# Performance work log

Measured on AMD Instinct MI355X. Metric: run time of the kernel, lower is better.

The kernel has to match this reference:

```python
"""Hybrid bidirectional encoder trunk with parallel head groups (Hymba-style), run for two request batches.

Each layer:
  h = RMSNorm(x)
  p = h @ W_in  (one combined projection whose columns are partitioned among three mixers)
    mixer A (short gated conv, D/4 channels):   gB * conv3_centred(gC * xA)
    mixer B (differential attention, D/2 width): (softmax(q1 k1^T) - lambda softmax(q2 k2^T)) v, sub-RMSNorm, *(1-lambda_init)
    mixer C (chunked spatial-gating MLP, D/4):   u * (W_s RMSNorm(v) + b) within 128-token chunks, per head group
  x = x + concat(A, B, C) @ W_out
  x = x + relu(RMSNorm(x) @ W_up)^2 @ W_down
Inputs:  x_prompt (BATCH, SEQ, D_MODEL), x_sample (DEC_BATCH, DEC_SEQ, D_MODEL), per-layer weights stacked on a leading DEPTH axis.
Outputs: (y_prompt (BATCH, SEQ, D_MODEL), y_sample (DEC_BATCH, DEC_SEQ, D_MODEL)).
"""
import math
import jax, jax.numpy as jnp
from jax import lax

D_MODEL = 2048
BATCH = 2
SEQ = 4096
DEPTH = 2
DEC_BATCH = 2
DEC_SEQ = 16384

CONV_CH = D_MODEL // 4
CONV_WIDTH = 3
ATT_HD = 64
ATT_VD = 2 * ATT_HD
ATT_WIDTH = D_MODEL // 2
ATT_HEADS = ATT_WIDTH // ATT_VD
ATT_QK = ATT_HEADS * 2 * ATT_HD
ROT_DIM = ATT_HD // 4
ROPE_THETA = 500000.0
Q_BLOCK = 128
MLP_WIDTH = D_MODEL // 4
CHUNK = 128
MLP_HD = 128
MLP_HEADS = MLP_WIDTH // MLP_HD
D_FF = 4 * D_MODEL
EPS = 1e-6
SPLIT_SIZES = (CONV_CH, CONV_CH, CONV_CH, ATT_QK, ATT_QK, ATT_WIDTH, MLP_WIDTH, MLP_WIDTH)
IN_WIDTH = 3 * CONV_CH + 2 * ATT_QK + ATT_WIDTH + 2 * MLP_WIDTH
MIX_WIDTH = CONV_CH + ATT_WIDTH + MLP_WIDTH


def rms_norm(x, g):
    xf = x.astype(jnp.float32)
    y = xf * lax.rsqrt(jnp.mean(xf * xf, axis=-1, keepdims=True) + EPS)
    return (y * g.astype(jnp.float32)).astype(x.dtype)


def rope_tables(s):
    inv = ROPE_THETA ** (-jnp.arange(0, ROT_DIM, 2, dtype=jnp.float32) / ROT_DIM)
    ang = jnp.arange(s, dtype=jnp.float32)[:, None] * inv[None, :]
    return jnp.cos(ang), jnp.sin(ang)


def apply_partial_rope(x, cos, sin):
    half = ROT_DIM // 2
    xf = x.astype(jnp.float32)
    x1 = xf[..., :half]
    x2 = xf[..., half:ROT_DIM]
    c = cos[None, :, None, None, :]
    s = sin[None, :, None, None, :]
    out = jnp.concatenate([x1 * c - x2 * s, x2 * c + x1 * s, xf[..., ROT_DIM:]], axis=-1)
    return out.astype(x.dtype)


def short_conv_mixer(xa, gb, gc, w_conv):
    z = gc * xa
    zp = jnp.pad(z, ((0, 0), (1, 1), (0, 0)))
    conv = w_conv[0] * zp[:, :-2] + w_conv[1] * zp[:, 1:-1] + w_conv[2] * zp[:, 2:]
    return gb * conv


def diff_attention(q, k, v, lam, g_subln, lambda_init):
    b, s = q.shape[0], q.shape[1]
    nb = s // Q_BLOCK
    qb = q.reshape(b, nb, Q_BLOCK, ATT_HEADS, 2, ATT_HD).swapaxes(0, 1)
    scale = ATT_HD ** -0.5

    def block(qblk):
        sc = jnp.einsum('bqhcd,bkhcd->bhcqk', qblk, k).astype(jnp.float32) * scale
        p = jax.nn.softmax(sc, axis=-1)
        a = p[:, :, 0] - lam * p[:, :, 1]
        return jnp.einsum('bhqk,bkhe->bqhe', a.astype(v.dtype), v)

    o = lax.map(block, qb)
    o = o.swapaxes(0, 1).reshape(b, s, ATT_HEADS, ATT_VD)
    o = rms_norm(o, g_subln) * (1.0 - lambda_init)
    return o.reshape(b, s, ATT_WIDTH)


def chunk_spatial_gating(u, v, w_s, b_s, g_v):
    b, s, _ = u.shape
    n = s // CHUNK
    vn = rms_norm(v.reshape(b, n, CHUNK, MLP_HEADS, MLP_HD), g_v)
    mixed = jnp.einsum('hqp,bnphd->bnqhd', w_s, vn) + b_s.T[None, None, :, :, None]
    return u * mixed.reshape(b, s, MLP_WIDTH)


def encoder_layer(x, l, cos, sin, norm1_g, w_in, conv_w, q_norm_g, k_norm_g,
                  lam_q1, lam_k1, lam_q2, lam_k2, subln_g, sgu_norm_g, sgu_w, sgu_b,
                  w_out, norm2_g, w_up, w_down):
    b, s, _ = x.shape
    h = rms_norm(x, norm1_g[l])
    proj = h @ w_in[l]
    points = []
    acc = 0
    for sz in SPLIT_SIZES[:-1]:
        acc += sz
        points.append(acc)
    a_x, a_b, a_c, q, k, v, c_u, c_v = jnp.split(proj, points, axis=-1)

    out_a = short_conv_mixer(a_x, a_b, a_c, conv_w[l])

    q = q.reshape(b, s, ATT_HEADS, 2, ATT_HD)
    k = k.reshape(b, s, ATT_HEADS, 2, ATT_HD)
    v = v.reshape(b, s, ATT_HEADS, ATT_VD)
    q = apply_partial_rope(rms_norm(q, q_norm_g[l]), cos, sin)
    k = apply_partial_rope(rms_norm(k, k_norm_g[l]), cos, sin)
    lambda_init = 0.8 - 0.6 * math.exp(-0.3 * l)
    lam = (jnp.exp(jnp.sum(lam_q1[l].astype(jnp.float32) * lam_k1[l].astype(jnp.float32)))
           - jnp.exp(jnp.sum(lam_q2[l].astype(jnp.float32) * lam_k2[l].astype(jnp.float32)))
           + lambda_init)
    out_b = diff_attention(q, k, v, lam, subln_g[l], lambda_init)

    out_c = chunk_spatial_gating(jax.nn.gelu(c_u), jax.nn.gelu(c_v), sgu_w[l], sgu_b[l], sgu_norm_g[l])

    mixed = jnp.concatenate([out_a, out_b, out_c], axis=-1)
    x = x + mixed @ w_out[l]

    h2 = rms_norm(x, norm2_g[l])
    x = x + jnp.square(jax.nn.relu(h2 @ w_up[l])) @ w_down[l]
    return x


def run_trunk(x, norm1_g, w_in, conv_w, q_norm_g, k_norm_g, lam_q1, lam_k1, lam_q2, lam_k2,
              subln_g, sgu_norm_g, sgu_w, sgu_b, w_out, norm2_g, w_up, w_down):
    cos, sin = rope_tables(x.shape[1])
    for l in range(DEPTH):
        x = encoder_layer(x, l, cos, sin, norm1_g, w_in, conv_w, q_norm_g, k_norm_g,
                          lam_q1, lam_k1, lam_q2, lam_k2, subln_g, sgu_norm_g, sgu_w, sgu_b,
                          w_out, norm2_g, w_up, w_down)
    return x


def setup_inputs(seed: int = 0) -> dict:
    key = jax.random.key(seed)
    ks = jax.random.split(key, 20)
    f32 = jnp.float32

    def nrm(k, shape, scale):
        return jax.random.normal(k, shape, f32) * scale

    def gain(k, shape):
        return 1.0 + 0.02 * jax.random.normal(k, shape, f32)

    return {
        "x_prompt": nrm(ks[0], (BATCH, SEQ, D_MODEL), 1.0),
        "x_sample": nrm(ks[1], (DEC_BATCH, DEC_SEQ, D_MODEL), 1.0),
        "norm1_g": gain(ks[2], (DEPTH, D_MODEL)),
        "w_in": nrm(ks[3], (DEPTH, D_MODEL, IN_WIDTH), D_MODEL ** -0.5),
        "conv_w": nrm(ks[4], (DEPTH, CONV_WIDTH, CONV_CH), CONV_WIDTH ** -0.5),
        "q_norm_g": gain(ks[5], (DEPTH, ATT_HD)),
        "k_norm_g": gain(ks[6], (DEPTH, ATT_HD)),
        "lam_q1": nrm(ks[7], (DEPTH, ATT_HD), 0.1),
        "lam_k1": nrm(ks[8], (DEPTH, ATT_HD), 0.1),
        "lam_q2": nrm(ks[9], (DEPTH, ATT_HD), 0.1),
        "lam_k2": nrm(ks[10], (DEPTH, ATT_HD), 0.1),
        "subln_g": gain(ks[11], (DEPTH, ATT_VD)),
        "sgu_norm_g": gain(ks[12], (DEPTH, MLP_HD)),
        "sgu_w": nrm(ks[13], (DEPTH, MLP_HEADS, CHUNK, CHUNK), CHUNK ** -0.5),
        "sgu_b": 1.0 + nrm(ks[14], (DEPTH, MLP_HEADS, CHUNK), 0.01),
        "w_out": nrm(ks[15], (DEPTH, MIX_WIDTH, D_MODEL), MIX_WIDTH ** -0.5),
        "norm2_g": gain(ks[16], (DEPTH, D_MODEL)),
        "w_up": nrm(ks[17], (DEPTH, D_MODEL, D_FF), D_MODEL ** -0.5),
        "w_down": nrm(ks[18], (DEPTH, D_FF, D_MODEL), D_FF ** -0.5),
    }


def reference(x_prompt, x_sample, norm1_g, w_in, conv_w, q_norm_g, k_norm_g, lam_q1, lam_k1,
              lam_q2, lam_k2, subln_g, sgu_norm_g, sgu_w, sgu_b, w_out, norm2_g, w_up, w_down):
    y_prompt = run_trunk(x_prompt, norm1_g, w_in, conv_w, q_norm_g, k_norm_g, lam_q1, lam_k1,
                         lam_q2, lam_k2, subln_g, sgu_norm_g, sgu_w, sgu_b, w_out, norm2_g,
                         w_up, w_down)
    y_sample = run_trunk(x_sample, norm1_g, w_in, conv_w, q_norm_g, k_norm_g, lam_q1, lam_k1,
                         lam_q2, lam_k2, subln_g, sgu_norm_g, sgu_w, sgu_b, w_out, norm2_g,
                         w_up, w_down)
    return (y_prompt, y_sample)
```

## Files before the change

kernel.hip:

```cpp
#include <hip/hip_runtime.h>
#include <hip/hip_cooperative_groups.h>
#include <hip/hip_bf16.h>
#include <cstdio>
#include <cstdint>
namespace cg = cooperative_groups;
namespace pg8 {
#define PG8_LAS __attribute__((address_space(3)))
typedef unsigned short bf16_t;
typedef short bf16x8 __attribute__((ext_vector_type(8)));
typedef float f32x4 __attribute__((ext_vector_type(4)));
typedef unsigned u32x4 __attribute__((ext_vector_type(4)));
constexpr int BM = 256, BK = 64, HALF = 128, HTB = HALF * BK * 2  , STAGE_BYTES = 8 * HTB, NXCD = 8, WGM = 8;

__host__ __device__ __forceinline__ int lds_byte(int r, int c) { const int st = (r >> 4) * 2 + (c >> 5), rr = r & 15, cc = c & 31, ob = rr * 64 + cc * 2; return st * 1024 + (ob ^ (((ob >> 9) & 1) << 5)); }
__host__ __device__ __forceinline__ void stage_rc(int b, int& R, int& C) { const int st = b / 1024, sb = b % 1024, swz = sb ^ (((sb >> 9) & 1) << 5); R = (st >> 1) * 16 + swz / 64; C = (st & 1) * 32 + (swz % 64) / 2; }
__host__ __device__ __forceinline__ int perm32(int rho) { const int n = rho >> 4, i = rho & 15; return 8 * (i >> 2) + 4 * n + (i & 3); }

struct Unit { int pm, pn; };
struct Gemm { const bf16_t* A; const bf16_t* Bt; int M, N, K, lda, ldb; };

struct StaticOrder {
    int nM, nN, nwg, G, c;
    __host__ __device__ void init(int M, int N, int G_, int c_) { nM = M / BM; nN = N / BM; nwg = nM * nN; G = G_; c = c_; }
    __host__ __device__ bool next(int i, Unit& u) const {
        const long L = (long)i * G + c; if (L >= nwg) return false;
        int wgid = (int)L; { const int q = nwg / NXCD, r = nwg % NXCD, xcd = wgid % NXCD, off = wgid / NXCD; wgid = (xcd < r ? xcd * (q + 1) : r * (q + 1) + (xcd - r) * q) + off; }
        const int nig = WGM * nN, gid = wgid / nig, fm = gid * WGM, gsz = (nM - fm) < WGM ? (nM - fm) : WGM;
        u.pm = fm + ((wgid % nig) % gsz); u.pn = (wgid % nig) / gsz; return true;
    }
    __device__ __forceinline__ void a_ready(const Unit&) const {}
    __device__ __forceinline__ void done(const Unit&) const {}
};

__device__ __forceinline__ unsigned cvt_pk_bf16(float lo, float hi) { unsigned r; asm volatile("v_cvt_pk_bf16_f32 %0, %1, %2" : "=v"(r) : "v"(lo), "v"(hi)); return r; }
typedef float f32x2 __attribute__((ext_vector_type(2)));
typedef unsigned u32x2 __attribute__((ext_vector_type(2)));
template <int ACT> struct EpiBf16 {
    static constexpr bool PERM = true, AFTER_DRAIN = false;
    bf16_t* O; int ldc;
    __device__ __forceinline__ void operator()(const f32x4 (&acc)[2][2][4][2], const Unit& u, int wr, int wc, int fr, int fq) const {
        const int row0 = u.pm * BM + wr * 64 + fr; const int col0 = u.pn * BM + wc * 32 + 8 * fq;
#pragma unroll
        for (int ai = 0; ai < 2; ++ai)
#pragma unroll
            for (int m = 0; m < 4; ++m) { bf16_t* rowp = O + (size_t)(row0 + ai * HALF + m * 16) * ldc + col0;
#pragma unroll
                for (int bj = 0; bj < 2; ++bj) { f32x4 v0 = acc[ai][bj][m][0], v1 = acc[ai][bj][m][1];
                    if (ACT == 2) {
#pragma unroll
                        for (int e = 0; e < 4; ++e) { float a = fmaxf(v0[e], 0.f), b = fmaxf(v1[e], 0.f); v0[e] = a * a; v1[e] = b * b; } }
                    u32x4 w; w.x = cvt_pk_bf16(v0[0], v0[1]); w.y = cvt_pk_bf16(v0[2], v0[3]); w.z = cvt_pk_bf16(v1[0], v1[1]); w.w = cvt_pk_bf16(v1[2], v1[3]);
                    *(u32x4*)(rowp + bj * HALF) = w; } }
    }
};
struct EpiResF32 {
    static constexpr bool PERM = false, AFTER_DRAIN = false;
    const float* res_lo; const float* res_hi; int split_pm; float* out; int ldc;
    __device__ __forceinline__ void operator()(const f32x4 (&acc)[2][2][4][2], const Unit& u, int wr, int wc, int fr, int fq) const {
        const float* rbase = (u.pm < split_pm) ? res_lo : (res_hi - (size_t)split_pm * BM * ldc);
        const int col0 = u.pn * BM + wc * 32 + 4 * fq;
#pragma unroll
        for (int ai = 0; ai < 2; ++ai)
#pragma unroll
            for (int m = 0; m < 4; ++m) { const size_t off = (size_t)(u.pm * BM + ai * HALF + wr * 64 + m * 16 + fr) * ldc + col0;
#pragma unroll
                for (int bj = 0; bj < 2; ++bj)
#pragma unroll
                    for (int n = 0; n < 2; ++n) { const f32x4 bs = *(const f32x4*)(rbase + off + bj * HALF + n * 16); *(f32x4*)(out + off + bj * HALF + n * 16) = bs + acc[ai][bj][m][n]; }
                if (m == 3) asm volatile("" ::: "memory"); }
    }
};
template <class Epi, class Sched, bool ALIGN_EPI = false, bool SP2 = false>
__device__ __forceinline__ void gemm_phase(PG8_LAS unsigned char* lds, const Gemm g, const Sched& S, const Epi& E) {
    int tid = threadIdx.x; asm volatile("" : "+v"(tid));
    const int wid = __builtin_amdgcn_readfirstlane(tid >> 6), lane = tid & 63, wr = wid >> 2, wc = wid & 3, fr = lane & 15, fq = lane >> 4;
    const int K = g.K, nt = K / BK;
    unsigned voffA[2], voffB[2];
#pragma unroll
    for (int i = 0; i < 2; ++i) { int R, C; stage_rc(tid * 16 + i * 8192, R, C); const int Rb = Epi::PERM ? ((R & ~31) + perm32(R & 31)) : R;
        voffA[i] = (unsigned)(R * g.lda + C) * 2u; voffB[i] = (unsigned)(Rb * g.ldb + C) * 2u; }
    const size_t kstep = (size_t)(BK * 2);
    const size_t hstepA = (size_t)HALF * g.lda * 2, hstepB = (size_t)HALF * g.ldb * 2;
    const size_t tstepA = 2 * hstepA, tstepB = 2 * hstepB;
    const unsigned ldsw = (unsigned)wid * 1024u;
    const int aoff = lds_byte(wr * 64 + fr, fq * 8), boff = lds_byte(wc * 32 + fr, fq * 8);
#define PG8_SA(b, h) (((b) * 2 + (h)) * HTB)
#define PG8_SB(b, h) ((4 + (b) * 2 + (h)) * HTB)
#define PG8_STAGE(bufoff, gbase, voff) do { _Pragma("unroll") for (int _i = 0; _i < 2; ++_i) \
        __builtin_amdgcn_global_load_lds((const unsigned*)((const char*)(gbase) + (voff)[_i]), (PG8_LAS unsigned*)(lds + (bufoff) + ldsw + _i * 8192), 16, 0, 0); } while (0)
#define PG8_LDA(dst, b, h) do { _Pragma("unroll") for (int m = 0; m < 4; ++m) _Pragma("unroll") for (int k = 0; k < 2; ++k) dst[m][k] = *(const PG8_LAS bf16x8*)(lds + PG8_SA(b, h) + aoff + m * 2048 + k * 1024); } while (0)
#define PG8_LDB(dst, b, h) do { _Pragma("unroll") for (int n = 0; n < 2; ++n) _Pragma("unroll") for (int k = 0; k < 2; ++k) dst[n][k] = *(const PG8_LAS bf16x8*)(lds + PG8_SB(b, h) + boff + n * 2048 + k * 1024); } while (0)
#define PG8_MMA(ai, bj, At, Bt) do { __builtin_amdgcn_s_setprio(1); _Pragma("unroll") for (int m = 0; m < 4; ++m) _Pragma("unroll") for (int n = 0; n < 2; ++n) _Pragma("unroll") for (int k = 0; k < 2; ++k) \
        acc[ai][bj][m][n] = __builtin_amdgcn_mfma_f32_16x16x32_bf16(Bt[n][k], At[m][k], acc[ai][bj][m][n], 0, 0, 0); __builtin_amdgcn_s_setprio(0); } while (0)
#define PG8_WAIT_V(n) asm volatile("s_waitcnt vmcnt(" #n ")" ::: "memory")
#define PG8_WAIT_L(n) asm volatile("s_waitcnt lgkmcnt(" #n ")" ::: "memory")
#define PG8_BAR __builtin_amdgcn_s_barrier()
#define PG8_SCHED __builtin_amdgcn_sched_barrier(0)
    Unit cur, nxt; int ui = 0;
    if (!S.next(0, cur)) return;
    f32x4 acc[2][2][4][2];
#pragma unroll
    for (int a = 0; a < 2; ++a)
#pragma unroll
        for (int b = 0; b < 2; ++b)
#pragma unroll
            for (int m = 0; m < 4; ++m)
#pragma unroll
                for (int n = 0; n < 2; ++n) acc[a][b][m][n] = (f32x4){0.f, 0.f, 0.f, 0.f};
    bf16x8 At[4][2], B0[2][2], B1[2][2];
    const char* cA = (const char*)g.A + (size_t)cur.pm * tstepA; const char* cB = (const char*)g.Bt + (size_t)cur.pn * tstepB;
    S.a_ready(cur);
    if constexpr (SP2) {
        PG8_STAGE(PG8_SB(0, 0), cB, voffB); PG8_STAGE(PG8_SB(0, 1), cB + hstepB, voffB); PG8_STAGE(PG8_SA(0, 0), cA, voffA); PG8_STAGE(PG8_SA(0, 1), cA + hstepA, voffA);
        if (wr == 1) PG8_BAR;
        PG8_WAIT_V(2); PG8_BAR;
        PG8_STAGE(PG8_SB(1, 0), cB + kstep, voffB); PG8_STAGE(PG8_SA(1, 0), cA + kstep, voffA); PG8_STAGE(PG8_SB(1, 1), cB + hstepB + kstep, voffB);
        PG8_WAIT_V(6); PG8_BAR;
    } else {
        PG8_STAGE(PG8_SB(0, 0), cB, voffB); PG8_STAGE(PG8_SA(0, 0), cA, voffA); PG8_STAGE(PG8_SB(0, 1), cB + hstepB, voffB); PG8_STAGE(PG8_SA(0, 1), cA + hstepA, voffA);
        if (wr == 1) PG8_BAR;
        PG8_WAIT_V(4); PG8_BAR;
        PG8_STAGE(PG8_SB(1, 0), cB + kstep, voffB); PG8_STAGE(PG8_SA(1, 0), cA + kstep, voffA); PG8_STAGE(PG8_SB(1, 1), cB + hstepB + kstep, voffB);
        PG8_WAIT_V(6); PG8_BAR;
    }
    for (;;) {
        const bool has_next = S.next(ui + 1, nxt);
        const char* nA = has_next ? (const char*)g.A + (size_t)nxt.pm * tstepA : cA; const char* nB = has_next ? (const char*)g.Bt + (size_t)nxt.pn * tstepB : cB;
        for (int t = 0; t < nt; t += 2) {
            const bool last = (t == nt - 2);
            const char* a1 = cA + (size_t)(t + 1) * kstep;
            const char* a2 = last ? nA : cA + (size_t)(t + 2) * kstep; const char* b2 = last ? nB : cB + (size_t)(t + 2) * kstep;
            const char* a3 = a2 + kstep; const char* b3 = b2 + kstep;
            if (last && has_next) S.a_ready(nxt);
            if constexpr (SP2) {
            PG8_LDB(B0, 0, 0); PG8_LDB(B1, 0, 1); PG8_SCHED; PG8_LDA(At, 0, 0); PG8_STAGE(PG8_SA(1, 1), a1 + hstepA, voffA);
            PG8_WAIT_V(8); PG8_WAIT_L(0); PG8_BAR; PG8_MMA(0, 0, At, B0); PG8_MMA(0, 1, At, B1); PG8_BAR; PG8_SCHED;
            PG8_LDA(At, 0, 1); PG8_STAGE(PG8_SB(0, 0), b2, voffB); PG8_STAGE(PG8_SB(0, 1), b2 + hstepB, voffB); PG8_STAGE(PG8_SA(0, 0), a2, voffA);
            PG8_WAIT_V(8); PG8_WAIT_L(0); PG8_BAR; PG8_MMA(1, 0, At, B0); PG8_MMA(1, 1, At, B1); PG8_BAR; PG8_SCHED;
            PG8_LDB(B0, 1, 0); PG8_LDB(B1, 1, 1); PG8_SCHED; PG8_LDA(At, 1, 0); PG8_STAGE(PG8_SA(0, 1), a2 + hstepA, voffA);
            PG8_WAIT_V(8); PG8_WAIT_L(0); PG8_BAR; PG8_MMA(0, 0, At, B0); PG8_MMA(0, 1, At, B1); PG8_BAR; PG8_SCHED;
            PG8_LDA(At, 1, 1); PG8_STAGE(PG8_SB(1, 0), b3, voffB); PG8_STAGE(PG8_SB(1, 1), b3 + hstepB, voffB); PG8_STAGE(PG8_SA(1, 0), a3, voffA);
            PG8_WAIT_V(8); PG8_WAIT_L(0); PG8_BAR; PG8_MMA(1, 0, At, B0); PG8_MMA(1, 1, At, B1); PG8_BAR; PG8_SCHED;
            } else {
            PG8_LDB(B0, 0, 0); PG8_SCHED; PG8_LDA(At, 0, 0); PG8_STAGE(PG8_SA(1, 1), a1 + hstepA, voffA);
            PG8_WAIT_L(8); PG8_BAR; PG8_WAIT_L(0); PG8_MMA(0, 0, At, B0); PG8_BAR; PG8_SCHED;
            PG8_LDB(B1, 0, 1); PG8_STAGE(PG8_SB(0, 0), b2, voffB);
            PG8_BAR; PG8_WAIT_L(0); PG8_MMA(0, 1, At, B1); PG8_BAR;
            PG8_LDA(At, 0, 1); PG8_STAGE(PG8_SA(0, 0), a2, voffA);
            PG8_BAR; PG8_WAIT_L(0); PG8_MMA(1, 0, At, B0); PG8_BAR; PG8_SCHED;
            PG8_STAGE(PG8_SB(0, 1), b2 + hstepB, voffB);
            PG8_WAIT_V(6); PG8_BAR; PG8_MMA(1, 1, At, B1); PG8_BAR;
// ... 16 lines not shown
            for (int b = 0; b < 2; ++b)
#pragma unroll
                for (int m = 0; m < 4; ++m)
#pragma unroll
                    for (int n = 0; n < 2; ++n) acc[a][b][m][n] = (f32x4){0.f, 0.f, 0.f, 0.f};
        cur = nxt; cA = nA; cB = nB; ++ui;
        if constexpr (ALIGN_EPI) { if (wr == 1) PG8_BAR; }
    }
    PG8_WAIT_V(0);
    if constexpr (!ALIGN_EPI) { if (wr == 0) PG8_BAR; }
    PG8_BAR;
    if constexpr (Epi::AFTER_DRAIN) { E.fused(acc, cur, wr, wc, fr, fq, lds, wid, lane); S.done(cur); }
#undef PG8_SA
#undef PG8_SB
#undef PG8_STAGE
#undef PG8_LDA
#undef PG8_LDB
#undef PG8_MMA
#undef PG8_WAIT_V
#undef PG8_WAIT_L
#undef PG8_BAR
#undef PG8_SCHED
}
}

#ifndef PROBE_REP_ATT
#define PROBE_REP_ATT 1
#endif
#ifndef PROBE_REP_UP
#define PROBE_REP_UP 1
#endif
#ifndef PROBE_XSYNC
#define PROBE_XSYNC 0
#endif
#ifndef PROBE_REP_MISC
#define PROBE_REP_MISC 1
#endif
#ifndef PROBE_REP_WIN
#define PROBE_REP_WIN 1
#endif
#ifndef PHM
#define PHM 127
#endif
#ifndef MK_SINGLE
#define MK_SINGLE 1
#endif
constexpr int DM = 2048, MP = 8192, M_ALL = 40960, SEQ_P = 4096, SEQ_S = 16384, INW = 5632, DFF = 8192, NLAYER = 2;
constexpr int OFF_AX = 0, OFF_AB = 512, OFF_AC = 1024, OFF_Q = 1536, OFF_K = 2560, OFF_V = 3584, OFF_CU = 4608, OFF_CV = 5120;
constexpr int MIX_A = 0, MIX_B = 512, MIX_C = 1536;
constexpr float EPS = 1e-6f;
constexpr float C2 = 0.18033688011112042f;
constexpr size_t MiB = 1u << 20;
constexpr int LDH = DFF + 128;
constexpr size_t WS_WT = 1 * MiB, WT_LAYER = 96 * MiB, WT_IN = 0, WT_OUT = 22 * MiB, WT_UP = 30 * MiB, WT_DN = 62 * MiB;
constexpr size_t WS_XN = 194 * MiB, WS_H = 356 * MiB, WS_PROJ = 356 * MiB, WS_MIX = 796 * MiB, WS_END = 1008 * MiB;
static_assert(WT_DN + (size_t)DM * LDH * 2 <= WT_LAYER && WS_WT + 2 * WT_LAYER <= WS_XN && WS_XN + (size_t)M_ALL * DM * 2 <= WS_H && WS_PROJ + (size_t)M_ALL * INW * 2 <= WS_MIX && WS_MIX + (size_t)M_ALL * DM * 2 <= WS_END && WS_H + (size_t)M_ALL * LDH * 2 <= WS_END, "ws map");
constexpr int NWAVES = 8, LDS_BYTES = 147456;

typedef unsigned short bf16;
typedef unsigned v4u __attribute__((ext_vector_type(4)));
typedef unsigned v2u __attribute__((ext_vector_type(2)));
typedef float f32x4 __attribute__((ext_vector_type(4)));
#define DI __device__ __forceinline__

DI unsigned pk2(float lo, float hi) { return pg8::cvt_pk_bf16(lo, hi); }
DI float bflo(unsigned u) { return __uint_as_float(u << 16); }
DI float bfhi(unsigned u) { return __uint_as_float(u & 0xffff0000u); }
DI float wave_sum(float v) {
#pragma unroll
    for (int o = 1; o < 64; o <<= 1) v += __shfl_xor(v, o);
    return v;
}
DI float wave_max(float v) {
#pragma unroll
    for (int o = 1; o < 64; o <<= 1) v = fmaxf(v, __shfl_xor(v, o));
    return v;
}
DI float gelu_tanh(float x) {
    const float z = x * (0.7978845608028654f + 0.035677408136300125f * x * x);
    const float e = __builtin_amdgcn_exp2f(-2.8853900817779268f * z);
    return x * __builtin_amdgcn_rcpf(1.0f + e);
}

DI void transpose_item(const float* W, int K, int N, bf16* WT, int ldt, float* scr, int item, int lane) {
    const int nblk = N / 32, kb = item / nblk, nb = item % nblk, k0 = 64 * kb, n0 = 32 * nb;
#pragma unroll 32
    for (int i = 0; i < 32; ++i) { const int kk = 2 * i + (lane >> 5); scr[kk * 33 + (lane & 31)] = W[(size_t)(k0 + kk) * N + n0 + (lane & 31)]; }
    asm volatile("s_waitcnt lgkmcnt(0)" ::: "memory");
    const int c = lane & 7;
#pragma unroll
    for (int j = 0; j < 4; ++j) { const int n = (lane >> 3) + 8 * j; const float* s = scr + (8 * c) * 33 + n;
        v4u o; o.x = pk2(s[0 * 33], s[1 * 33]); o.y = pk2(s[2 * 33], s[3 * 33]); o.z = pk2(s[4 * 33], s[5 * 33]); o.w = pk2(s[6 * 33], s[7 * 33]);
        *(v4u*)(WT + (size_t)(n0 + n) * ldt + k0 + 8 * c) = o; }
    asm volatile("s_waitcnt lgkmcnt(0)" ::: "memory");
}
DI void norm_row(const float* xrow, const float* g, bf16* orow, int lane) {
    const f32x4* xr = (const f32x4*)xrow + lane; const f32x4* gr = (const f32x4*)g + lane;
    f32x4 v[8]; float s = 0.f;
#pragma unroll
    for (int j = 0; j < 8; ++j) { v[j] = xr[64 * j]; s += (v[j].x * v[j].x + v[j].y * v[j].y) + (v[j].z * v[j].z + v[j].w * v[j].w); }
    const float rstd = 1.0f / sqrtf(wave_sum(s) * (1.f / DM) + EPS);
    v2u* o8 = (v2u*)orow + lane;
#pragma unroll
    for (int j = 0; j < 8; ++j) { const f32x4 gg = gr[64 * j]; v2u w; w.x = pk2(v[j].x * rstd * gg.x, v[j].y * rstd * gg.y); w.y = pk2(v[j].z * rstd * gg.z, v[j].w * rstd * gg.w); o8[64 * j] = w; }
}

__constant__ double ROPE_INV[8] = {1.0, 0.19392274474868576, 0.03760603093086393, 0.007292664737217109, 0.001414213562373095, 0.0002742481756762073, 5.318295896944988e-05, 1.031338537721246e-05};
DI void qk_row(bf16* P, int row, int pos, const float* qg, const float* kg, int lane) {
    bf16* p = P + (size_t)row * INW + OFF_Q + lane * 32;
    v4u raw[4];
#pragma unroll
    for (int i = 0; i < 4; ++i) raw[i] = *(const v4u*)(p + 8 * i);
    float x[32];
#pragma unroll
    for (int i = 0; i < 4; ++i) { x[8 * i + 0] = bflo(raw[i].x); x[8 * i + 1] = bfhi(raw[i].x); x[8 * i + 2] = bflo(raw[i].y); x[8 * i + 3] = bfhi(raw[i].y);
        x[8 * i + 4] = bflo(raw[i].z); x[8 * i + 5] = bfhi(raw[i].z); x[8 * i + 6] = bflo(raw[i].w); x[8 * i + 7] = bfhi(raw[i].w); }
    float ss = 0.f;
#pragma unroll
    for (int i = 0; i < 32; ++i) ss += x[i] * x[i];
    ss += __shfl_xor(ss, 1);
    const float rstd = 1.0f / sqrtf(ss * (1.f / 64.f) + EPS);
    const bool isq = lane < 32; const int half = lane & 1;
    const float* g = (isq ? qg : kg) + half * 32;
#pragma unroll
    for (int i = 0; i < 8; ++i) { const f32x4 gg = *(const f32x4*)(g + 4 * i); x[4 * i] *= rstd * gg.x; x[4 * i + 1] *= rstd * gg.y; x[4 * i + 2] *= rstd * gg.z; x[4 * i + 3] *= rstd * gg.w; }
    const double t = (double)pos * ROPE_INV[lane & 7] * 0.15915494309189535;
    const float fr = (float)(t - rint(t));
    const float cs = __builtin_amdgcn_cosf(fr), sn = __builtin_amdgcn_sinf(fr);
#pragma unroll
    for (int i = 0; i < 8; ++i) { const float c = __shfl(cs, i), s = __shfl(sn, i);
        if (half == 0) { const float a = x[i], b = x[i + 8]; x[i] = a * c - b * s; x[i + 8] = b * c + a * s; } }
    const float sc = isq ? C2 : 1.0f;
#pragma unroll
    for (int i = 0; i < 4; ++i) { v4u w; w.x = pk2(x[8 * i] * sc, x[8 * i + 1] * sc); w.y = pk2(x[8 * i + 2] * sc, x[8 * i + 3] * sc); w.z = pk2(x[8 * i + 4] * sc, x[8 * i + 5] * sc); w.w = pk2(x[8 * i + 6] * sc, x[8 * i + 7] * sc);
        *(v4u*)(p + 8 * i) = w; }
}
DI void unpack8(const v4u r, float* x) { x[0] = bflo(r.x); x[1] = bfhi(r.x); x[2] = bflo(r.y); x[3] = bfhi(r.y); x[4] = bflo(r.z); x[5] = bfhi(r.z); x[6] = bflo(r.w); x[7] = bfhi(r.w); }
DI void conv_row(const bf16* P, bf16* MIX, int row, int pos, int S, const float* cw, int lane) {
    const bf16* p = P + (size_t)row * INW + lane * 8;
    const v4u z4 = {0u, 0u, 0u, 0u};
    const v4u xa0 = *(const v4u*)(p + OFF_AX), gc0 = *(const v4u*)(p + OFF_AC), gb0 = *(const v4u*)(p + OFF_AB);
    const v4u xam = pos > 0 ? *(const v4u*)(p - INW + OFF_AX) : z4, gcm = pos > 0 ? *(const v4u*)(p - INW + OFF_AC) : z4;
    const v4u xap = pos < S - 1 ? *(const v4u*)(p + INW + OFF_AX) : z4, gcp = pos < S - 1 ? *(const v4u*)(p + INW + OFF_AC) : z4;
    float a0[8], c0[8], b0[8], am[8], cm[8], ap[8], cp[8];
    unpack8(xa0, a0); unpack8(gc0, c0); unpack8(gb0, b0); unpack8(xam, am); unpack8(gcm, cm); unpack8(xap, ap); unpack8(gcp, cp);
    float w0[8], w1[8], w2[8];
#pragma unroll
    for (int i = 0; i < 2; ++i) { const f32x4 a = *(const f32x4*)(cw + lane * 8 + 4 * i), b = *(const f32x4*)(cw + 512 + lane * 8 + 4 * i), c = *(const f32x4*)(cw + 1024 + lane * 8 + 4 * i);
        w0[4 * i] = a.x; w0[4 * i + 1] = a.y; w0[4 * i + 2] = a.z; w0[4 * i + 3] = a.w; w1[4 * i] = b.x; w1[4 * i + 1] = b.y; w1[4 * i + 2] = b.z; w1[4 * i + 3] = b.w;
        w2[4 * i] = c.x; w2[4 * i + 1] = c.y; w2[4 * i + 2] = c.z; w2[4 * i + 3] = c.w; }
    float o[8];
#pragma unroll
    for (int j = 0; j < 8; ++j) o[j] = b0[j] * (w0[j] * (cm[j] * am[j]) + w1[j] * (c0[j] * a0[j]) + w2[j] * (cp[j] * ap[j]));
    v4u w; w.x = pk2(o[0], o[1]); w.y = pk2(o[2], o[3]); w.z = pk2(o[4], o[5]); w.w = pk2(o[6], o[7]);
    *(v4u*)(MIX + (size_t)row * DM + MIX_A + lane * 8) = w;
}

namespace att {
using bf16x8 = __attribute__((ext_vector_type(8))) short;
using s16x4  = __attribute__((ext_vector_type(4))) short;
using f32x16 = __attribute__((ext_vector_type(16))) float;
using u32x4  = __attribute__((ext_vector_type(4))) unsigned;
constexpr int KVBLK = 64;
constexpr int SHM_V = 16384, SHM_K = 16384, SCR_OFF = 98304;
#define KSWZ(row, colB) ((row) * 256 + ((colB) ^ (((row) & 7) << 4)))
#define SBAR() __builtin_amdgcn_sched_barrier(0)
DI int crow(int r, int hi) { return (r & 3) + 8 * (r >> 2) + 4 * hi; }
DI unsigned cvtpk(float lo, float hi) { unsigned r; asm volatile("v_cvt_pk_bf16_f32 %0, %1, %2" : "=v"(r) : "v"(lo), "v"(hi)); return r; }
DI int v_st(int k, int c) { const int kk = (k & ~0xC) | ((k & 4) << 1) | ((k & 8) >> 1); return ((kk >> 3) * 4 + (c >> 5)) * 512 + ((kk & 7) * 32 + (c & 31)) * 2; }
DI int v_rd_base(int lane) { return ((lane & 3) << 3) | (((lane >> 2) & 3) << 6) | (((lane >> 4) & 1) << 5) | (((lane >> 5) & 1) << 8); }
constexpr int v_rd_off(int d0, int ks, int half) { return d0 * 512 + ks * 4096 + half * 2048; }
template <int OFF> DI s16x4 tr_read(int vb) { s16x4 r; asm volatile("ds_read_b64_tr_b16 %0, %1 offset:%2" : "=&v"(r) : "v"(vb), "i"(OFF) : "memory"); return r; }
template <int D0> DI void pv_one(f32x16& od, int vb, bf16x8 pa0, bf16x8 pa1, bf16x8 pa2, bf16x8 pa3) {
  const s16x4 l0 = tr_read<v_rd_off(D0, 0, 0)>(vb), h0 = tr_read<v_rd_off(D0, 0, 1)>(vb), l1 = tr_read<v_rd_off(D0, 1, 0)>(vb), h1 = tr_read<v_rd_off(D0, 1, 1)>(vb);
  const s16x4 l2 = tr_read<v_rd_off(D0, 2, 0)>(vb), h2 = tr_read<v_rd_off(D0, 2, 1)>(vb), l3 = tr_read<v_rd_off(D0, 3, 0)>(vb), h3 = tr_read<v_rd_off(D0, 3, 1)>(vb);
  asm volatile("s_waitcnt lgkmcnt(0)" ::: "memory"); SBAR();
#define PK(L, H) (bf16x8){L[0], L[1], L[2], L[3], H[0], H[1], H[2], H[3]}
  od = __builtin_amdgcn_mfma_f32_32x32x16_bf16(pa0, PK(l0, h0), od, 0, 0, 0);
  od = __builtin_amdgcn_mfma_f32_32x32x16_bf16(pa1, PK(l1, h1), od, 0, 0, 0);
  od = __builtin_amdgcn_mfma_f32_32x32x16_bf16(pa2, PK(l2, h2), od, 0, 0, 0);
  od = __builtin_amdgcn_mfma_f32_32x32x16_bf16(pa3, PK(l3, h3), od, 0, 0, 0);
#undef PK
}
DI void pv_d0(f32x16* o, int vb, bf16x8 pa0, bf16x8 pa1, bf16x8 pa2, bf16x8 pa3) {
  pv_one<0>(o[0], vb, pa0, pa1, pa2, pa3); pv_one<1>(o[1], vb, pa0, pa1, pa2, pa3); pv_one<2>(o[2], vb, pa0, pa1, pa2, pa3); pv_one<3>(o[3], vb, pa0, pa1, pa2, pa3);
}
template <bool SHIFT> DI void qkt(f32x16& p0, f32x16& p1, const char* Ks, const bf16x8* qr, int r32, int hi, int c, float negmb) {
// ... 170 lines not shown
        f32x16 acc = {};
#pragma unroll
        for (int ks = 0; ks < 8; ++ks) { const bf16x8 b = *reinterpret_cast<const bf16x8*>(vnT + (32 * db + r32) * 136 + 16 * ks + 8 * hi);
            acc = __builtin_amdgcn_mfma_f32_32x32x16_bf16(a[ks], b, acc, 0, 0, 0); }
        const int d = 32 * db + r32;
#pragma unroll
        for (int i = 0; i < 16; ++i) { const int q = 32 * qb + att::crow(i, hi); const size_t tok = (size_t)chunk * 128 + q;
            const float uval = gelu_tanh(__uint_as_float((unsigned)P[tok * INW + OFF_CU + hd * 128 + d] << 16));
            MIX[tok * DM + MIX_C + hd * 128 + d] = (bf16)(pk2(uval * (acc[i] + bs[q]), 0.f) & 0xffffu); }
    }
    __syncthreads();
}

#define LAS __attribute__((address_space(3)))
#define XB_TMO      128
#define XB_XCNT(j)  (256  + 64 * (j))
#define XB_XSUB(j)  (1280 + 64 * (j))
#define XB_XGEN(j)  (2304 + 64 * (j))
#define XB_TOP      3328
#define XB_TOPGEN   3392
#define XCD_BAR_WORDS 3456
#define XB_SPIN_CAP (1u << 18)

__device__ __forceinline__ unsigned xb_ld(unsigned* p)              { return __hip_atomic_load(p, __ATOMIC_RELAXED, __HIP_MEMORY_SCOPE_AGENT); }
__device__ __forceinline__ unsigned xb_add(unsigned* p, unsigned v) { return __hip_atomic_fetch_add(p, v, __ATOMIC_RELAXED, __HIP_MEMORY_SCOPE_AGENT); }
__device__ __forceinline__ unsigned xb_xcc_id() { return (unsigned)__builtin_amdgcn_s_getreg((3 << 11) | 20) & 0xFu; }
#define XB_SPIN(cond, bar) do { unsigned _sp = 0; while (cond) { __builtin_amdgcn_s_sleep(1); \
    if ((++_sp & 255u) == 0u) { if (xb_ld(&(bar)[XB_TMO])) break; if (_sp > XB_SPIN_CAP) { atomicAdd(&(bar)[XB_TMO], 1u); break; } } } } while (0)

struct XcdBarrier {
    unsigned* bar; unsigned x;
    volatile LAS unsigned* st;
};

__device__ __forceinline__ XcdBarrier xcd_barrier_post(unsigned* bar, volatile LAS unsigned* st) {
    XcdBarrier b; b.bar = bar; b.x = xb_xcc_id(); b.st = st;
    if (threadIdx.x == 0) (void)xb_add(&bar[XB_XCNT(b.x)], 1u);
    return b;
}
__device__ __forceinline__ void xcd_barrier_complete(unsigned* bar, unsigned x, unsigned& nloc, unsigned& nx) {
    const unsigned G = gridDim.x * gridDim.y * gridDim.z;
    unsigned sum, cnt, mine, sp = 0u;
    for (;;) {
        sum = 0u; cnt = 0u; mine = 0u;
#pragma unroll
        for (unsigned j = 0; j < 16; ++j) { const unsigned c = xb_ld(&bar[XB_XCNT(j)]); sum += c; cnt += (c > 0u) ? 1u : 0u; mine = (j == x) ? c : mine; }
        if (sum == G) break;
        __builtin_amdgcn_s_sleep(1);
        if ((++sp & 255u) == 0u) { if (xb_ld(&bar[XB_TMO])) break; if (sp > XB_SPIN_CAP) { atomicAdd(&bar[XB_TMO], 1u); break; } }
    }
    nloc = mine > 0u ? mine : 1u; nx = cnt > 0u ? cnt : 1u;
}

__device__ __forceinline__ void xcd_barrier(const XcdBarrier& b) {
    asm volatile("s_waitcnt vmcnt(0)" ::: "memory");
    __syncthreads();
    if (threadIdx.x == 0) {
        unsigned* bar = b.bar;
        __builtin_amdgcn_s_waitcnt(0);
        unsigned nloc = b.st[0], nx = b.st[1];
        if (nloc == 0u) { xcd_barrier_complete(bar, b.x, nloc, nx); b.st[0] = nloc; b.st[1] = nx; }
        const unsigned old = xb_add(&bar[XB_XSUB(b.x)], 1u);
        const unsigned gen = old / nloc;
        if (old + 1u == (gen + 1u) * nloc) {
            __builtin_amdgcn_fence(__ATOMIC_RELEASE, "agent");
            asm volatile("s_waitcnt vmcnt(0)" ::: "memory");
            const unsigned og = xb_add(&bar[XB_TOP], 1u);
            const unsigned tg = og / nx;
            if (og + 1u == (tg + 1u) * nx) xb_add(&bar[XB_TOPGEN], 1u);
            else XB_SPIN(xb_ld(&bar[XB_TOPGEN]) == tg, bar);
            __builtin_amdgcn_fence(__ATOMIC_ACQUIRE, "agent");
            xb_add(&bar[XB_XGEN(b.x)], 1u);
            asm volatile("s_waitcnt vmcnt(0)" ::: "memory");
        } else {
            XB_SPIN(xb_ld(&bar[XB_XGEN(b.x)]) == gen, bar);
            __builtin_amdgcn_fence(__ATOMIC_ACQUIRE, "agent");
            asm volatile("s_waitcnt vmcnt(0)" ::: "memory");
        }
    }
    __syncthreads();
}

struct Args { const float* in[19]; float* out; unsigned char* ws; int ph_lo, ph_hi; };
constexpr int N_PHASES = 1 + 8 * NLAYER - 1;

__global__ void __launch_bounds__(NWAVES * 64, 2) mk_fwd(Args args) {
    extern __shared__ __attribute__((aligned(16))) unsigned char lds[];
    cg::grid_group grid = cg::this_grid();
    const int G = gridDim.x; const int bx = blockIdx.x; const int vcu = (G % 8 == 0) ? (bx % 8) * (G / 8) + bx / 8 : bx;
    const int NGW = G * NWAVES;
    unsigned char* ws = args.ws;
    const float* xp = args.in[0]; const float* xs = args.in[1];
    float* out = args.out;
    bf16* XN = (bf16*)(ws + WS_XN); bf16* PROJ = (bf16*)(ws + WS_PROJ); bf16* MIX = (bf16*)(ws + WS_MIX); bf16* HB = (bf16*)(ws + WS_H);

    volatile LAS unsigned* MISC = (volatile LAS unsigned*)((LAS unsigned char*)lds + 131072 + 320);
    if (threadIdx.x < 32) MISC[threadIdx.x] = 0u;
    __syncthreads();
    const XcdBarrier bar = xcd_barrier_post((unsigned*)ws, MISC + 8);
    for (int ph = args.ph_lo; ph < args.ph_hi; ++ph) {
        int tid = threadIdx.x; asm volatile("" : "+v"(tid));
        const int lane = tid & 63, wave = __builtin_amdgcn_readfirstlane(tid >> 6), gw = vcu * NWAVES + wave;
        const int l = (ph - 1) >> 3, k = (ph == 0) ? -1 : ((ph - 1) & 7);
        const unsigned char* wl = ws + WS_WT + (size_t)(l < 0 ? 0 : l) * WT_LAYER;
        if (ph == 0) {
#if PHM & 1
            for (int rep = 0; rep < PROBE_REP_MISC; ++rep) {
            float* scr = (float*)(lds + wave * 16384);
            constexpr int I_IN = 32 * 176, I_OUT = 32 * 64, I_UP = 32 * 256, I_DN = 128 * 64, I_L = I_IN + I_OUT + I_UP + I_DN;
            for (int it = gw; it < NLAYER * I_L; it += NGW) {
                const int ll = it / I_L; int r = it % I_L; unsigned char* wb = ws + WS_WT + (size_t)ll * WT_LAYER;
                if (r < I_IN) { transpose_item(args.in[3] + (size_t)ll * DM * INW, DM, INW, (bf16*)(wb + WT_IN), DM, scr, r, lane); continue; } r -= I_IN;
                if (r < I_OUT) { transpose_item(args.in[15] + (size_t)ll * DM * DM, DM, DM, (bf16*)(wb + WT_OUT), DM, scr, r, lane); continue; } r -= I_OUT;
                if (r < I_UP) { transpose_item(args.in[17] + (size_t)ll * DM * DFF, DM, DFF, (bf16*)(wb + WT_UP), DM, scr, r, lane); continue; } r -= I_UP;
                transpose_item(args.in[18] + (size_t)ll * DFF * DM, DFF, DM, (bf16*)(wb + WT_DN), LDH, scr, r, lane);
            }
            for (int m = gw; m < M_ALL; m += NGW) norm_row(m < MP ? xp + (size_t)m * DM : xs + (size_t)(m - MP) * DM, args.in[2], XN + (size_t)m * DM, lane);
            }
#endif
        } else if (k == 0) {
#if PHM & 2
            pg8::Gemm g{XN, (const bf16*)(wl + WT_IN), M_ALL, INW, DM, DM, DM}; pg8::StaticOrder S; S.init(M_ALL, INW, G, bx);
            pg8::EpiBf16<0> E{PROJ, INW};
            for (int rep = 0; rep < PROBE_REP_WIN; ++rep)
            pg8::gemm_phase<pg8::EpiBf16<0>, pg8::StaticOrder, true, true>((PG8_LAS unsigned char*)lds, g, S, E);
#endif
        } else if (k == 1) {
#if PHM & 4
            const float* qg = args.in[5] + l * 64; const float* kg = args.in[6] + l * 64; const float* cw = args.in[4] + l * 1536;
            for (int m = gw; m < M_ALL; m += NGW) {
                const int pos = m < MP ? (m & (SEQ_P - 1)) : ((m - MP) & (SEQ_S - 1)); const int S = m < MP ? SEQ_P : SEQ_S;
                qk_row(PROJ, m, pos, qg, kg, lane);
                conv_row(PROJ, MIX, m, pos, S, cw, lane);
            }
            for (int u = vcu; u < (M_ALL / 128) * 4; u += G) { const int chunk = u >> 2, hd = u & 3;
                sgu_unit(PROJ, MIX, chunk, hd, args.in[13] + ((size_t)l * 4 + hd) * 128 * 128, args.in[14] + (l * 4 + hd) * 128, args.in[12] + l * 128, (char*)lds); }
#endif
        } else if (k == 2) {
#if PHM & 8
            const float linit = (l == 0) ? 0.2f : 0.35550906759096934f;
            const float s1 = wave_sum(args.in[7][l * 64 + lane] * args.in[8][l * 64 + lane]), s2 = wave_sum(args.in[9][l * 64 + lane] * args.in[10][l * 64 + lane]);
            const float lam = __uint_as_float(__builtin_amdgcn_readfirstlane(__float_as_uint(expf(s1) - expf(s2) + linit)));
            const float gq = wave_max(fabsf(args.in[5][l * 64 + lane])), gk = wave_max(fabsf(args.in[6][l * 64 + lane]));
            const float negmb = __uint_as_float(__builtin_amdgcn_readfirstlane(__float_as_uint(-(C2 * 64.0f * gq * gk))));
            for (int rep = 0; rep < PROBE_REP_ATT; ++rep)
            for (int t = vcu; t < 2560; t += G) {
                int pair, qb, seq, seqrow0;
                if (t < 2048) { const int i = t >> 8, v = t & 255; const int idx = (v >> 5) * 256 + i * 32 + (v & 31); pair = idx >> 7; qb = idx & 127; seq = SEQ_S; seqrow0 = MP + (pair >> 3) * SEQ_S; }
                else { const int t2 = t - 2048, i = t2 >> 8, v = t2 & 255; pair = 2 * (v >> 5) + i; qb = v & 31; seq = SEQ_P; seqrow0 = (pair >> 3) * SEQ_P; }
                const int h = pair & 7; const size_t row0 = (size_t)seqrow0 + (size_t)qb * 128;
                if (negmb >= -64.0f)
                att::attn_unit<false>(PROJ + row0 * INW + OFF_Q + h * 128, PROJ + (size_t)seqrow0 * INW + OFF_K + h * 128, PROJ + (size_t)seqrow0 * INW + OFF_V + h * 128,
                               MIX + row0 * DM + MIX_B + h * 128, seq, (char*)lds, 0.f, lam, args.in[11] + l * 128, 1.0f - linit);
                else
                att::attn_unit<true>(PROJ + row0 * INW + OFF_Q + h * 128, PROJ + (size_t)seqrow0 * INW + OFF_K + h * 128, PROJ + (size_t)seqrow0 * INW + OFF_V + h * 128,
                               MIX + row0 * DM + MIX_B + h * 128, seq, (char*)lds, negmb, lam, args.in[11] + l * 128, 1.0f - linit);
            }
#endif
        } else if (k == 3 || k == 6) {
#if PHM & 16
            pg8::Gemm g; if (k == 3) g = pg8::Gemm{MIX, (const bf16*)(wl + WT_OUT), M_ALL, DM, DM, DM, DM}; else g = pg8::Gemm{HB, (const bf16*)(wl + WT_DN), M_ALL, DM, DFF, LDH, LDH};
            pg8::StaticOrder S; S.init(M_ALL, DM, G, bx);
            pg8::EpiResF32 E; if (k == 3 && l == 0) E = pg8::EpiResF32{xp, xs, MP / 256, out, DM}; else E = pg8::EpiResF32{out, out, 0, out, DM};
            pg8::gemm_phase<pg8::EpiResF32, pg8::StaticOrder, true, true>((PG8_LAS unsigned char*)lds, g, S, E);
#endif
        } else if (k == 4 || k == 7) {
#if PHM & 32
            const float* gn = (k == 4) ? args.in[16] + l * DM : args.in[2] + (l + 1) * DM;
            for (int rep = 0; rep < PROBE_REP_MISC; ++rep)
            for (int m = gw; m < M_ALL; m += NGW) norm_row(out + (size_t)m * DM, gn, XN + (size_t)m * DM, lane);
#endif
        } else {
#if PHM & 64
            pg8::Gemm g{XN, (const bf16*)(wl + WT_UP), M_ALL, DFF, DM, DM, DM}; pg8::StaticOrder S; S.init(M_ALL, DFF, G, bx);
            pg8::EpiBf16<2> E{HB, LDH};
            for (int rep = 0; rep < PROBE_REP_UP; ++rep)
            pg8::gemm_phase<pg8::EpiBf16<2>, pg8::StaticOrder, true, true>((PG8_LAS unsigned char*)lds, g, S, E);
#endif
        }
        if (ph + 1 < args.ph_hi) { if (ph == args.ph_lo) grid.sync(); else xcd_barrier(bar); }
    }
}

extern "C" void kernel_launch(void* const* d_in, const int* in_sizes, int n_in, void* d_out, int out_size, void* d_ws, size_t ws_size, hipStream_t stream) {
    static int grid = 0;
    if (grid == 0) {
        if (n_in != 19 || out_size != M_ALL * DM || ws_size < WS_END) { fprintf(stderr, "kernel_launch: unexpected shapes: n_in %d out %d ws %zu (need %zu)\n", n_in, out_size, ws_size, (size_t)WS_END); grid = -1; return; }
        int dev = 0, cus = 0, per_cu = 0;
        if (hipGetDevice(&dev) != hipSuccess || hipDeviceGetAttribute(&cus, hipDeviceAttributeMultiprocessorCount, dev) != hipSuccess) { fprintf(stderr, "kernel_launch: device query failed\n"); grid = -1; return; }
        if (hipFuncSetAttribute((const void*)mk_fwd, hipFuncAttributeMaxDynamicSharedMemorySize, LDS_BYTES) != hipSuccess) { fprintf(stderr, "kernel_launch: hipFuncSetAttribute failed\n"); grid = -1; return; }
        if (hipOccupancyMaxActiveBlocksPerMultiprocessor(&per_cu, (const void*)mk_fwd, NWAVES * 64, LDS_BYTES) != hipSuccess || per_cu < 1) { fprintf(stderr, "kernel_launch: occupancy query gave %d\n", per_cu); per_cu = 1; }
        (void)hipGetLastError();
        grid = cus * 1;
        fprintf(stderr, "kernel_launch: grid %d (cus %d, per_cu %d)\n", grid, cus, per_cu);
    }
    if (grid < 0) return;
    if (hipMemsetAsync(d_ws, 0, 65536, stream) != hipSuccess) { fprintf(stderr, "kernel_launch: memset failed\n"); return; }
    Args a{};
    for (int i = 0; i < 19; ++i) a.in[i] = (const float*)d_in[i];
    a.out = (float*)d_out; a.ws = (unsigned char*)d_ws;
#if MK_SINGLE
    a.ph_lo = 0; a.ph_hi = N_PHASES;
    { void* kargs[] = {&a}; hipError_t e = hipLaunchCooperativeKernel((const void*)mk_fwd, dim3(grid), dim3(NWAVES * 64), kargs, LDS_BYTES, stream);
      if (e != hipSuccess) fprintf(stderr, "kernel_launch: cooperative launch failed: %s\n", hipGetErrorString(e)); }
#else
    for (int ph = 0; ph < N_PHASES; ++ph) { a.ph_lo = ph; a.ph_hi = ph + 1; void* kargs[] = {&a};
        hipError_t e = hipLaunchCooperativeKernel((const void*)mk_fwd, dim3(grid), dim3(NWAVES * 64), kargs, LDS_BYTES, stream);
        if (e != hipSuccess) { fprintf(stderr, "kernel_launch: cooperative launch %d failed: %s\n", ph, hipGetErrorString(e)); break; } }
#endif
}
```

Baseline: 14.72 ms.

## Fuse RMSNorm into GEMM epilogues via weight-folded gains and row sum-of-squares

The two standalone RMSNorm phases per layer are removed. Norm gains are folded into the transposed W_in and W_up weights. The residual GEMM epilogue now writes a bf16 copy of x and atomically accumulates per-row sums of squares, and the following GEMM epilogue rescales each row by its rsqrt. This cuts two grid-wide phases and barriers per layer plus their extra passes over the activations, at the cost of float atomics and normalising after a bf16 matmul of unnormalised x, which could shift numerics.

```diff
diff --git a/kernel.hip b/kernel.hip
--- a/kernel.hip
+++ b/kernel.hip
@@ -37,15 +37,21 @@
 typedef unsigned u32x2 __attribute__((ext_vector_type(2)));
 template <int ACT> struct EpiBf16 {
     static constexpr bool PERM = true, AFTER_DRAIN = false;
-    bf16_t* O; int ldc;
+    bf16_t* O; int ldc; const float* rowss;
     __device__ __forceinline__ void operator()(const f32x4 (&acc)[2][2][4][2], const Unit& u, int wr, int wc, int fr, int fq) const {
         const int row0 = u.pm * BM + wr * 64 + fr; const int col0 = u.pn * BM + wc * 32 + 8 * fq;
+        float rs[2][4];
 #pragma unroll
         for (int ai = 0; ai < 2; ++ai)
 #pragma unroll
+            for (int m = 0; m < 4; ++m) rs[ai][m] = rowss[row0 + ai * HALF + m * 16];
+#pragma unroll
+        for (int ai = 0; ai < 2; ++ai)
+#pragma unroll
             for (int m = 0; m < 4; ++m) { bf16_t* rowp = O + (size_t)(row0 + ai * HALF + m * 16) * ldc + col0;
-#pragma unroll
-                for (int bj = 0; bj < 2; ++bj) { f32x4 v0 = acc[ai][bj][m][0], v1 = acc[ai][bj][m][1];
+                const float sc = 1.0f / sqrtf(rs[ai][m] * (1.0f / 2048.0f) + 1e-6f);
+#pragma unroll
+                for (int bj = 0; bj < 2; ++bj) { f32x4 v0 = acc[ai][bj][m][0] * sc, v1 = acc[ai][bj][m][1] * sc;
                     if (ACT == 2) {
 #pragma unroll
                         for (int e = 0; e < 4; ++e) { float a = fmaxf(v0[e], 0.f), b = fmaxf(v1[e], 0.f); v0[e] = a * a; v1[e] = b * b; } }
@@ -54,19 +60,24 @@
     }
 };
 struct EpiResF32 {
-    static constexpr bool PERM = false, AFTER_DRAIN = false;
-    const float* res_lo; const float* res_hi; int split_pm; float* out; int ldc;
+    static constexpr bool PERM = true, AFTER_DRAIN = false;
+    const float* res_lo; const float* res_hi; int split_pm; float* out; int ldc; bf16_t* xb; int ldx; float* rowss;
     __device__ __forceinline__ void operator()(const f32x4 (&acc)[2][2][4][2], const Unit& u, int wr, int wc, int fr, int fq) const {
         const float* rbase = (u.pm < split_pm) ? res_lo : (res_hi - (size_t)split_pm * BM * ldc);
-        const int col0 = u.pn * BM + wc * 32 + 4 * fq;
+        const int col0 = u.pn * BM + wc * 32 + 8 * fq;
 #pragma unroll
         for (int ai = 0; ai < 2; ++ai)
 #pragma unroll
-            for (int m = 0; m < 4; ++m) { const size_t off = (size_t)(u.pm * BM + ai * HALF + wr * 64 + m * 16 + fr) * ldc + col0;
-#pragma unroll
-                for (int bj = 0; bj < 2; ++bj)
-#pragma unroll
-                    for (int n = 0; n < 2; ++n) { const f32x4 bs = *(const f32x4*)(rbase + off + bj * HALF + n * 16); *(f32x4*)(out + off + bj * HALF + n * 16) = bs + acc[ai][bj][m][n]; }
+            for (int m = 0; m < 4; ++m) { const int row = u.pm * BM + ai * HALF + wr * 64 + m * 16 + fr; const size_t off = (size_t)row * ldc + col0; float ss = 0.f;
+#pragma unroll
+                for (int bj = 0; bj < 2; ++bj) {
+                    const f32x4 v0 = *(const f32x4*)(rbase + off + bj * HALF) + acc[ai][bj][m][0], v1 = *(const f32x4*)(rbase + off + bj * HALF + 4) + acc[ai][bj][m][1];
+                    *(f32x4*)(out + off + bj * HALF) = v0; *(f32x4*)(out + off + bj * HALF + 4) = v1;
+                    if (xb) { u32x4 w; w.x = cvt_pk_bf16(v0[0], v0[1]); w.y = cvt_pk_bf16(v0[2], v0[3]); w.z = cvt_pk_bf16(v1[0], v1[1]); w.w = cvt_pk_bf16(v1[2], v1[3]);
+                        *(u32x4*)(xb + (size_t)row * ldx + col0 + bj * HALF) = w;
+                        ss += (v0[0] * v0[0] + v0[1] * v0[1]) + (v0[2] * v0[2] + v0[3] * v0[3]) + (v1[0] * v1[0] + v1[1] * v1[1]) + (v1[2] * v1[2] + v1[3] * v1[3]); } }
+                if (xb) { ss += __shfl_xor(ss, 16); ss += __shfl_xor(ss, 32);
+                    if (fq == 0) __hip_atomic_fetch_add(rowss + row, ss, __ATOMIC_RELAXED, __HIP_MEMORY_SCOPE_AGENT); }
                 if (m == 3) asm volatile("" ::: "memory"); }
     }
 };
@@ -249,10 +260,10 @@
     return x * __builtin_amdgcn_rcpf(1.0f + e);
 }
 
-DI void transpose_item(const float* W, int K, int N, bf16* WT, int ldt, float* scr, int item, int lane) {
+DI void transpose_item(const float* W, int K, int N, bf16* WT, int ldt, const float* gain, float* scr, int item, int lane) {
     const int nblk = N / 32, kb = item / nblk, nb = item % nblk, k0 = 64 * kb, n0 = 32 * nb;
 #pragma unroll 32
-    for (int i = 0; i < 32; ++i) { const int kk = 2 * i + (lane >> 5); scr[kk * 33 + (lane & 31)] = W[(size_t)(k0 + kk) * N + n0 + (lane & 31)]; }
+    for (int i = 0; i < 32; ++i) { const int kk = 2 * i + (lane >> 5); scr[kk * 33 + (lane & 31)] = W[(size_t)(k0 + kk) * N + n0 + (lane & 31)] * (gain ? gain[k0 + kk] : 1.0f); }
     asm volatile("s_waitcnt lgkmcnt(0)" ::: "memory");
     const int c = lane & 7;
 #pragma unroll
@@ -261,15 +272,16 @@
         *(v4u*)(WT + (size_t)(n0 + n) * ldt + k0 + 8 * c) = o; }
     asm volatile("s_waitcnt lgkmcnt(0)" ::: "memory");
 }
-DI void norm_row(const float* xrow, const float* g, bf16* orow, int lane) {
-    const f32x4* xr = (const f32x4*)xrow + lane; const f32x4* gr = (const f32x4*)g + lane;
+DI void xb_row(const float* xrow, bf16* orow, float* ssp, int lane) {
+    const f32x4* xr = (const f32x4*)xrow + lane;
     f32x4 v[8]; float s = 0.f;
 #pragma unroll
     for (int j = 0; j < 8; ++j) { v[j] = xr[64 * j]; s += (v[j].x * v[j].x + v[j].y * v[j].y) + (v[j].z * v[j].z + v[j].w * v[j].w); }
-    const float rstd = 1.0f / sqrtf(wave_sum(s) * (1.f / DM) + EPS);
+    s = wave_sum(s);
+    if (lane == 0) *ssp = s;
     v2u* o8 = (v2u*)orow + lane;
 #pragma unroll
-    for (int j = 0; j < 8; ++j) { const f32x4 gg = gr[64 * j]; v2u w; w.x = pk2(v[j].x * rstd * gg.x, v[j].y * rstd * gg.y); w.y = pk2(v[j].z * rstd * gg.z, v[j].w * rstd * gg.w); o8[64 * j] = w; }
+    for (int j = 0; j < 8; ++j) { v2u w; w.x = pk2(v[j].x, v[j].y); w.y = pk2(v[j].z, v[j].w); o8[64 * j] = w; }
 }
 
 __constant__ double ROPE_INV[8] = {1.0, 0.19392274474868576, 0.03760603093086393, 0.007292664737217109, 0.001414213562373095, 0.0002742481756762073, 5.318295896944988e-05, 1.031338537721246e-05};
@@ -606,7 +618,7 @@
 }
 
 struct Args { const float* in[19]; float* out; unsigned char* ws; int ph_lo, ph_hi; };
-constexpr int N_PHASES = 1 + 8 * NLAYER - 1;
+constexpr int N_PHASES = 1 + 6 * NLAYER;
 
 __global__ void __launch_bounds__(NWAVES * 64, 2) mk_fwd(Args args) {
     extern __shared__ __attribute__((aligned(16))) unsigned char lds[];
@@ -625,7 +637,8 @@
     for (int ph = args.ph_lo; ph < args.ph_hi; ++ph) {
         int tid = threadIdx.x; asm volatile("" : "+v"(tid));
         const int lane = tid & 63, wave = __builtin_amdgcn_readfirstlane(tid >> 6), gw = vcu * NWAVES + wave;
-        const int l = (ph - 1) >> 3, k = (ph == 0) ? -1 : ((ph - 1) & 7);
+        const int l = (ph - 1) / 6, k = (ph == 0) ? -1 : ((ph - 1) % 6);
+        float* const RS = (float*)(ws + 65536);
         const unsigned char* wl = ws + WS_WT + (size_t)(l < 0 ? 0 : l) * WT_LAYER;
         if (ph == 0) {
 #if PHM & 1
@@ -634,18 +647,19 @@
             constexpr int I_IN = 32 * 176, I_OUT = 32 * 64, I_UP = 32 * 256, I_DN = 128 * 64, I_L = I_IN + I_OUT + I_UP + I_DN;
             for (int it = gw; it < NLAYER * I_L; it += NGW) {
                 const int ll = it / I_L; int r = it % I_L; unsigned char* wb = ws + WS_WT + (size_t)ll * WT_LAYER;
-                if (r < I_IN) { transpose_item(args.in[3] + (size_t)ll * DM * INW, DM, INW, (bf16*)(wb + WT_IN), DM, scr, r, lane); continue; } r -= I_IN;
-                if (r < I_OUT) { transpose_item(args.in[15] + (size_t)ll * DM * DM, DM, DM, (bf16*)(wb + WT_OUT), DM, scr, r, lane); continue; } r -= I_OUT;
-                if (r < I_UP) { transpose_item(args.in[17] + (size_t)ll * DM * DFF, DM, DFF, (bf16*)(wb + WT_UP), DM, scr, r, lane); continue; } r -= I_UP;
-                transpose_item(args.in[18] + (size_t)ll * DFF * DM, DFF, DM, (bf16*)(wb + WT_DN), LDH, scr, r, lane);
+                if (r < I_IN) { transpose_item(args.in[3] + (size_t)ll * DM * INW, DM, INW, (bf16*)(wb + WT_IN), DM, args.in[2] + ll * DM, scr, r, lane); continue; } r -= I_IN;
+                if (r < I_OUT) { transpose_item(args.in[15] + (size_t)ll * DM * DM, DM, DM, (bf16*)(wb + WT_OUT), DM, nullptr, scr, r, lane); continue; } r -= I_OUT;
+                if (r < I_UP) { transpose_item(args.in[17] + (size_t)ll * DM * DFF, DM, DFF, (bf16*)(wb + WT_UP), DM, args.in[16] + ll * DM, scr, r, lane); continue; } r -= I_UP;
+                transpose_item(args.in[18] + (size_t)ll * DFF * DM, DFF, DM, (bf16*)(wb + WT_DN), LDH, nullptr, scr, r, lane);
             }
-            for (int m = gw; m < M_ALL; m += NGW) norm_row(m < MP ? xp + (size_t)m * DM : xs + (size_t)(m - MP) * DM, args.in[2], XN + (size_t)m * DM, lane);
+            for (int m = gw; m < M_ALL; m += NGW) xb_row(m < MP ? xp + (size_t)m * DM : xs + (size_t)(m - MP) * DM, XN + (size_t)m * DM, RS + m, lane);
+            for (int i = gw * 64 + lane; i < 3 * M_ALL; i += NGW * 64) RS[M_ALL + i] = 0.f;
             }
 #endif
         } else if (k == 0) {
 #if PHM & 2
             pg8::Gemm g{XN, (const bf16*)(wl + WT_IN), M_ALL, INW, DM, DM, DM}; pg8::StaticOrder S; S.init(M_ALL, INW, G, bx);
-            pg8::EpiBf16<0> E{PROJ, INW};
+            pg8::EpiBf16<0> E{PROJ, INW, RS + (size_t)(2 * l) * M_ALL};
             for (int rep = 0; rep < PROBE_REP_WIN; ++rep)
             pg8::gemm_phase<pg8::EpiBf16<0>, pg8::StaticOrder, true, true>((PG8_LAS unsigned char*)lds, g, S, E);
 #endif
@@ -681,23 +695,21 @@
                                MIX + row0 * DM + MIX_B + h * 128, seq, (char*)lds, negmb, lam, args.in[11] + l * 128, 1.0f - linit);
             }
 #endif
-        } else if (k == 3 || k == 6) {
+        } else if (k == 3 || k == 5) {
 #if PHM & 16
             pg8::Gemm g; if (k == 3) g = pg8::Gemm{MIX, (const bf16*)(wl + WT_OUT), M_ALL, DM, DM, DM, DM}; else g = pg8::Gemm{HB, (const bf16*)(wl + WT_DN), M_ALL, DM, DFF, LDH, LDH};
             pg8::StaticOrder S; S.init(M_ALL, DM, G, bx);
-            pg8::EpiResF32 E; if (k == 3 && l == 0) E = pg8::EpiResF32{xp, xs, MP / 256, out, DM}; else E = pg8::EpiResF32{out, out, 0, out, DM};
+            pg8::EpiResF32 E;
+            if (k == 3 && l == 0) E = pg8::EpiResF32{xp, xs, MP / 256, out, DM, XN, DM, RS + (size_t)1 * M_ALL};
+            else if (k == 3) E = pg8::EpiResF32{out, out, 0, out, DM, XN, DM, RS + (size_t)3 * M_ALL};
+            else if (l == 0) E = pg8::EpiResF32{out, out, 0, out, DM, XN, DM, RS + (size_t)2 * M_ALL};
+            else E = pg8::EpiResF32{out, out, 0, out, DM, nullptr, 0, nullptr};
             pg8::gemm_phase<pg8::EpiResF32, pg8::StaticOrder, true, true>((PG8_LAS unsigned char*)lds, g, S, E);
-#endif
-        } else if (k == 4 || k == 7) {
-#if PHM & 32
-            const float* gn = (k == 4) ? args.in[16] + l * DM : args.in[2] + (l + 1) * DM;
-            for (int rep = 0; rep < PROBE_REP_MISC; ++rep)
-            for (int m = gw; m < M_ALL; m += NGW) norm_row(out + (size_t)m * DM, gn, XN + (size_t)m * DM, lane);
 #endif
         } else {
 #if PHM & 64
             pg8::Gemm g{XN, (const bf16*)(wl + WT_UP), M_ALL, DFF, DM, DM, DM}; pg8::StaticOrder S; S.init(M_ALL, DFF, G, bx);
-            pg8::EpiBf16<2> E{HB, LDH};
+            pg8::EpiBf16<2> E{HB, LDH, RS + (size_t)(2 * l + 1) * M_ALL};
             for (int rep = 0; rep < PROBE_REP_UP; ++rep)
             pg8::gemm_phase<pg8::EpiBf16<2>, pg8::StaticOrder, true, true>((PG8_LAS unsigned char*)lds, g, S, E);
 #endif
```

Result: no change. 14.59 ms (-0.9%).
